# Kernel tuning notes

Measured on AMD Instinct MI355X. Metric: run time of the kernel, lower is better.

## Reference

```python
import math
import jax, jax.numpy as jnp
from jax import lax
import numpy as np

D_MODEL = 1024
BATCH = 16
SEQ = 256
DEPTH = 4
DEC_BATCH = 4
DEC_SEQ = 4096
PAST_LEN = 256

GRID_W = 64
H_A = 4
DK_A = 64
DV_A = 128
H_B = 4
DK_B = 64
DV_B = 128
H_C = 4
DK_C = 128
DV_C = 128
W_A = H_A * DV_A
W_B = H_B * DV_B
W_C = H_C * DV_C
N_DIR = 2
CONV_K = 5
CHUNK = 64
Q_BLOCK = 128
ROPE_BASE = 10000.0
EPS = 1e-6
IN_WIDTHS = (H_A * 2 * DK_A, H_A * 2 * DK_A, W_A, W_A,
             H_B * DK_B, H_B * DK_B, W_B, W_B,
             H_C * DK_C, H_C * DK_C, W_C, W_C, N_DIR * H_C, N_DIR * H_C,
             3 * D_MODEL)
D_IN = sum(IN_WIDTHS)


def rms_norm(x, w):
    xf = x.astype(jnp.float32)
    y = xf * lax.rsqrt(jnp.mean(xf * xf, axis=-1, keepdims=True) + EPS)
    return (y * w.astype(jnp.float32)).astype(x.dtype)


def l2_norm(x):
    xf = x.astype(jnp.float32)
    return (xf * lax.rsqrt(jnp.sum(xf * xf, axis=-1, keepdims=True) + EPS)).astype(x.dtype)


def axial_rope_tables(n_tokens, dim, dtype):
    n_rows = n_tokens // GRID_W
    row = jnp.repeat(jnp.arange(n_rows, dtype=jnp.float32), GRID_W)
    col = jnp.tile(jnp.arange(GRID_W, dtype=jnp.float32), n_rows)
    n_freq = dim // 4
    inv = 1.0 / (ROPE_BASE ** (jnp.arange(n_freq, dtype=jnp.float32) / n_freq))
    ar = row[:, None] * inv
    ac = col[:, None] * inv
    ang = jnp.concatenate([ar, ar, ac, ac], axis=-1)
    return jnp.cos(ang).astype(dtype), jnp.sin(ang).astype(dtype)


def apply_axial_rope(x, cos, sin):
    extra = x.ndim - 3
    c = cos.reshape(cos.shape[:1] + (1,) * extra + cos.shape[1:])
    s = sin.reshape(sin.shape[:1] + (1,) * extra + sin.shape[1:])
    d = x.shape[-1]
    xs = x.reshape(x.shape[:-1] + (2, 2, d // 4))
    rot = jnp.stack([-xs[..., 1, :], xs[..., 0, :]], axis=-2).reshape(x.shape)
    return x * c + rot * s


def depthwise_conv(x, w):
    k, ch = w.shape
    return lax.conv_general_dilated(x, w[:, None, :].astype(x.dtype), (1,), ((k // 2, k // 2),),
                                    dimension_numbers=('NWC', 'WIO', 'NWC'), feature_group_count=ch)


def diff_attention(q, k, v, lam):
    b, t, h, _, d = q.shape
    dv = v.shape[-1]
    nb = t // Q_BLOCK
    qb = jnp.moveaxis(q.reshape(b, nb, Q_BLOCK, h, 2, d), 1, 0)
    scale = d ** -0.5

    def one_block(qi):
        s = jnp.einsum('bqhmd,bshmd->bmhqs', qi, k).astype(jnp.float32) * scale
        p = jax.nn.softmax(s, axis=-1)
        wts = (p[:, 0] - lam * p[:, 1]).astype(v.dtype)
        return jnp.einsum('bhqs,bshe->bqhe', wts, v)

    o = lax.map(one_block, qb)
    return jnp.moveaxis(o, 0, 1).reshape(b, t, h, dv)


def _to_chunks(a):
    b, t = a.shape[:2]
    a = a.reshape((b, t // CHUNK, CHUNK) + a.shape[2:]).astype(jnp.float32)
    return jnp.moveaxis(a, (1, 3), (0, 2))


def _from_chunks(o):
    o = jnp.moveaxis(o, (0, 2), (1, 3))
    return o.reshape((o.shape[0], o.shape[1] * o.shape[2]) + o.shape[3:])


def retention_scan(q, k, v, log_gamma, s0):
    dk = q.shape[-1]
    qc = _to_chunks(q)
    kc = _to_chunks(k) * dk ** -0.5
    vc = _to_chunks(v)
    i = jnp.arange(CHUNK, dtype=jnp.float32)
    rel = i[:, None] - i[None, :]
    causal = rel >= 0
    dmat = jnp.where(causal, jnp.exp(jnp.where(causal, rel, 0.0)[None] * log_gamma[:, None, None]), 0.0)
    q_dec = jnp.exp((i + 1.0)[None] * log_gamma[:, None])
    k_dec = jnp.exp((CHUNK - 1.0 - i)[None] * log_gamma[:, None])
    c_dec = jnp.exp(CHUNK * log_gamma)

    def step(s, inp):
        q_i, k_i, v_i = inp
        intra = jnp.einsum('bhid,bhjd->bhij', q_i, k_i) * dmat
        o = (jnp.einsum('bhij,bhje->bhie', intra, v_i)
             + jnp.einsum('bhid,bhde->bhie', q_i, s) * q_dec[:, :, None])
        s = s * c_dec[:, None, None] + jnp.einsum('bhjd,bhje->bhde', k_i * k_dec[:, :, None], v_i)
        return s, o

    s, o = lax.scan(step, s0.astype(jnp.float32), (qc, kc, vc))
    return _from_chunks(o), s


def gated_delta_scan(q, k, v, g, beta, s0):
    dk = q.shape[-1]
    qc = _to_chunks(q) * dk ** -0.5
    kc = _to_chunks(k)
    vc = _to_chunks(v)
    gc = jnp.cumsum(_to_chunks(g), axis=-1)
    bc = _to_chunks(beta)[..., None]
    kb = kc * bc
    lower = jnp.tril(jnp.ones((CHUNK, CHUNK), dtype=bool))
    strict = jnp.tril(jnp.ones((CHUNK, CHUNK), dtype=jnp.float32), -1)
    decay = jnp.exp(jnp.where(lower, gc[..., :, None] - gc[..., None, :], -jnp.inf))
    a = jnp.einsum('nbhid,nbhjd->nbhij', kb, kc) * decay * strict
    eye = jnp.eye(CHUNK, dtype=jnp.float32)
    t_inv = lax.linalg.triangular_solve(a + eye, jnp.broadcast_to(eye, a.shape), left_side=True,
                                        lower=True, unit_diagonal=True)
    u = jnp.einsum('nbhij,nbhjd->nbhid', t_inv, vc * bc)
    w = jnp.einsum('nbhij,nbhjd->nbhid', t_inv, kb * jnp.exp(gc)[..., None])
    qk = jnp.einsum('nbhid,nbhjd->nbhij', qc, kc) * decay

    def step(s, inp):
        q_i, k_i, u_i, w_i, g_i, qk_i = inp
        v_new = u_i - jnp.einsum('bhcd,bhde->bhce', w_i, s)
        o = (jnp.einsum('bhcd,bhde->bhce', q_i * jnp.exp(g_i)[..., None], s)
             + jnp.einsum('bhij,bhje->bhie', qk_i, v_new))
        g_last = g_i[..., -1:]
        s = s * jnp.exp(g_last)[..., None] + jnp.einsum(
            'bhcd,bhce->bhde', k_i * jnp.exp(g_last - g_i)[..., None], v_new)
        return s, o

    s, o = lax.scan(step, s0.astype(jnp.float32), (qc, kc, u, w, gc, qk))
    return _from_chunks(o), s


def trunk_layer(x, mod, layer_idx, p, rope, ctx):
    b, t, _ = x.shape
    f32 = jnp.float32
    shift, scale, gate = jnp.split(mod, 3, axis=-1)
    h = rms_norm(x, p['norm_w']) * (1.0 + scale) + shift
    proj = h @ p['w_in']
    split_pts = np.cumsum(IN_WIDTHS)[:-1].tolist()
    (aq, ak, av, az, bq, bk, bv, bz, cq, ck, cv, cz, c_beta, c_alpha, merge_logits) = jnp.split(proj, split_pts, axis=-1)

    lam_init = 0.8 - 0.6 * math.exp(-0.3 * layer_idx)
    qa = rms_norm(aq.reshape(b, t, H_A, 2, DK_A), p['qk_norm_w'][0])
    ka = rms_norm(ak.reshape(b, t, H_A, 2, DK_A), p['qk_norm_w'][1])
    va = av.reshape(b, t, H_A, DV_A)
    if rope is not None:
        qa = apply_axial_rope(qa, rope[0], rope[1])
        ka_att = apply_axial_rope(ka, rope[0], rope[1])
    else:
        ka_att = ka
    lv = p['diff_lambda'].astype(f32)
    lam = jnp.exp(jnp.sum(lv[0] * lv[1])) - jnp.exp(jnp.sum(lv[2] * lv[3])) + lam_init
    if ctx is None:
        k_all, v_all = ka_att, va
    else:
        k_all = jnp.concatenate([ka_att, ctx[0].astype(ka_att.dtype)], axis=1)
        v_all = jnp.concatenate([va, ctx[1].astype(va.dtype)], axis=1)
    oa = rms_norm(diff_attention(qa, k_all, v_all, lam), p['subln_w']) * (1.0 - lam_init)
    ya = (oa.reshape(b, t, W_A) * jax.nn.silu(az)) @ p['w_branch'][0]

    qr = bq.reshape(b, t, H_B, DK_B)
    kr = bk.reshape(b, t, H_B, DK_B)
    vr = bv.reshape(b, t, H_B, DV_B)
    if rope is not None:
        qr = apply_axial_rope(qr, rope[0], rope[1])
        kr = apply_axial_rope(kr, rope[0], rope[1])
    log_gamma = jax.nn.log_sigmoid(p['ret_decay'].astype(f32))
    s_ret = jnp.zeros((b, N_DIR, H_B, DK_B, DV_B), f32) if ctx is None else ctx[2]
    or_f, sr_f = retention_scan(qr, kr, vr, log_gamma[0], s_ret[:, 0])
    or_b, sr_b = retention_scan(jnp.flip(qr, 1), jnp.flip(kr, 1), jnp.flip(vr, 1), log_gamma[1], s_ret[:, 1])
    orr = rms_norm((or_f + jnp.flip(or_b, 1)).astype(x.dtype), p['ret_norm_w'])
    yb = (orr.reshape(b, t, W_B) * jax.nn.silu(bz)) @ p['w_branch'][1]

    qkv = jax.nn.silu(depthwise_conv(jnp.concatenate([cq, ck, cv], axis=-1), p['conv_w']))
    cq, ck, cv = jnp.split(qkv, [H_C * DK_C, 2 * H_C * DK_C], axis=-1)
    qd = l2_norm(cq.reshape(b, t, H_C, DK_C))
    kd = l2_norm(ck.reshape(b, t, H_C, DK_C))
    vd = cv.reshape(b, t, H_C, DV_C)
    beta = jax.nn.sigmoid(c_beta.reshape(b, t, N_DIR, H_C).astype(f32))
    g = -jnp.exp(p['gdn_a_log'].astype(f32)) * jax.nn.softplus(
        c_alpha.reshape(b, t, N_DIR, H_C).astype(f32) + p['gdn_dt_bias'].astype(f32))
    s_gdn = jnp.zeros((b, N_DIR, H_C, DK_C, DV_C), f32) if ctx is None else ctx[3]
    od_f, sd_f = gated_delta_scan(qd, kd, vd, g[:, :, 0], beta[:, :, 0], s_gdn[:, 0])
    od_b, sd_b = gated_delta_scan(jnp.flip(qd, 1), jnp.flip(kd, 1), jnp.flip(vd, 1),
                                  jnp.flip(g[:, :, 1], 1), jnp.flip(beta[:, :, 1], 1), s_gdn[:, 1])
    od = rms_norm((od_f + jnp.flip(od_b, 1)).astype(x.dtype), p['gdn_norm_w'])
    yc = (od.reshape(b, t, W_C) * jax.nn.silu(cz)) @ p['w_branch'][2]

    g_a, g_b, g_c = jnp.split(jax.nn.sigmoid(merge_logits), 3, axis=-1)
    y = (g_a * ya + g_b * yb + g_c * yc) @ p['w_out']
    x = x + gate * y
    if ctx is None:
        return x, (ka, va, jnp.stack([sr_f, sr_b], axis=1).astype(x.dtype),
                   jnp.stack([sd_f, sd_b], axis=1).astype(x.dtype))
    return x, None


def setup_inputs(seed: int = 0) -> dict:
    key = jax.random.key(seed)
    ks = jax.random.split(key, 24)
    f32 = jnp.float32

    def nrm(k, shape, s):
        return s * jax.random.normal(k, shape, f32)

    ret_base = 1.0 - 2.0 ** (-5.0 - jnp.arange(H_B, dtype=f32))
    ret_logit = jnp.log(ret_base) - jnp.log1p(-ret_base)
    dt = jnp.exp(jax.random.uniform(ks[20], (DEPTH, N_DIR, H_C), f32, math.log(1e-3), math.log(1e-1)))
    return {
        'x_prompt': nrm(ks[0], (BATCH, SEQ, D_MODEL), 1.0),
        'x_sample': nrm(ks[1], (DEC_BATCH, DEC_SEQ, D_MODEL), 1.0),
        'cache_attn_k': nrm(ks[2], (DEC_BATCH, DEPTH, PAST_LEN, H_A, 2, DK_A), 1.0),
        'cache_attn_v': nrm(ks[3], (DEC_BATCH, DEPTH, PAST_LEN, H_A, DV_A), 1.0),
        'state_ret': nrm(ks[4], (DEC_BATCH, DEPTH, N_DIR, H_B, DK_B, DV_B), 1.0),
        'state_gdn': nrm(ks[5], (DEC_BATCH, DEPTH, N_DIR, H_C, DK_C, DV_C), 0.1),
        'c': nrm(ks[6], (DEC_BATCH, D_MODEL), 1.0),
        'c_ctx': nrm(ks[7], (D_MODEL,), 1.0),
        'norm_w': 1.0 + nrm(ks[8], (DEPTH, D_MODEL), 0.02),
        'w_ada': nrm(ks[9], (DEPTH, D_MODEL, 3 * D_MODEL), 0.5 * D_MODEL ** -0.5),
        'b_ada': nrm(ks[10], (DEPTH, 3 * D_MODEL), 0.01),
        'w_in': nrm(ks[11], (DEPTH, D_MODEL, D_IN), D_MODEL ** -0.5),
# ... rest of the reference not shown
```

## Files before the change

kernel.hip:

```cpp
#include <hip/hip_runtime.h>
#include <hip/hip_cooperative_groups.h>
#include <stdint.h>
#include <cstdio>
namespace cg = cooperative_groups;

typedef unsigned short bf16;
typedef __attribute__((ext_vector_type(8))) short bf16x8;
typedef __attribute__((ext_vector_type(4))) float f32x4;
#define DEV __device__ __forceinline__

constexpr int M_TOT = 20480;
constexpr int M_CTX = 4096;
constexpr float EPS = 1e-6f;

constexpr size_t SZ512 = (size_t)M_TOT * 512 * 2;
constexpr size_t OFF_MOD = 0;
constexpr size_t OFF_CNT = OFF_MOD + 245760;
constexpr size_t OFF_CS = OFF_CNT + 256;
constexpr size_t OFF_WINT = OFF_CS + 8192;
constexpr size_t OFF_WBT = OFF_WINT + 18350080;
constexpr size_t OFF_WOT = OFF_WBT + 3145728;
constexpr size_t OFF_H = OFF_WOT + 2097152;
constexpr size_t OFF_QA = OFF_H + 41943040;
constexpr size_t OFF_KA = OFF_QA + SZ512;
constexpr size_t OFF_AZ = OFF_KA + SZ512;
constexpr size_t OFF_BQ = OFF_AZ + SZ512;
constexpr size_t OFF_BK = OFF_BQ + SZ512 / 2;
constexpr size_t OFF_BV = OFF_BK + SZ512 / 2;
constexpr size_t OFF_BZ = OFF_BV + SZ512;
constexpr size_t OFF_CQ = OFF_BZ + SZ512;
constexpr size_t OFF_CK = OFF_CQ + SZ512;
constexpr size_t OFF_CV = OFF_CK + SZ512;
constexpr size_t OFF_CZ = OFF_CV + SZ512;
constexpr size_t OFF_BA = OFF_CZ + SZ512;
constexpr size_t OFF_VTC = OFF_BA + 1310720;
constexpr size_t OFF_VTL = OFF_VTC + 4194304;
constexpr size_t OFF_KC = OFF_VTL + 17825792;
constexpr size_t OFF_CQ2 = OFF_KC + 1048576;
constexpr size_t OFF_CK2 = OFF_CQ2 + SZ512;
constexpr size_t OFF_U = OFF_CK2 + SZ512;
constexpr size_t OFF_W = OFF_U + 2 * SZ512;
constexpr size_t OFF_QKD = OFF_W + 2 * SZ512;
constexpr size_t OFF_GC = OFF_QKD + 20971520;
constexpr size_t OFF_RU = OFF_GC + 655360;
constexpr size_t OFF_BAR = OFF_RU + 41943040;
constexpr size_t WS_NEED = OFF_BAR + 16384;

constexpr size_t OUT_K = 20971520;
constexpr size_t OUT_V = 29360128;
constexpr size_t OUT_RET = 37748736;
constexpr size_t OUT_GDN = 41943040;

struct Params {
  const float* in[23];
  float* out;
  unsigned char* ws;
};

union U8 {
  uint4 u;
  bf16x8 v;
  uint2 h[2];
  uint32_t w[4];
};

typedef __bf16 bf16v2 __attribute__((ext_vector_type(2)));
DEV bf16 f2bf(float f) { return __builtin_bit_cast(unsigned short, (__bf16)f); }
DEV float bf2f(bf16 b) { return __uint_as_float(((uint32_t)b) << 16); }
DEV uint32_t pack2(float a, float b) { bf16v2 v; v[0] = (__bf16)a; v[1] = (__bf16)b; return __builtin_bit_cast(uint32_t, v); }
DEV float lo2f(uint32_t w) { return __uint_as_float(w << 16); }
DEV float hi2f(uint32_t w) { return __uint_as_float(w & 0xffff0000u); }
DEV float sigm(float x) { return __builtin_amdgcn_rcpf(1.f + __expf(-x)); }
DEV float silu(float x) { return x * __builtin_amdgcn_rcpf(1.f + __expf(-x)); }
DEV f32x4 mfma16(bf16x8 a, bf16x8 b, f32x4 c) { return __builtin_amdgcn_mfma_f32_16x16x32_bf16(a, b, c, 0, 0, 0); }
DEV int raw_tid() { int t = threadIdx.x; asm volatile("" : "+v"(t)); return t; }
DEV int opaque_tid() { return raw_tid() & 255; }
DEV int vhalf() { return __builtin_amdgcn_readfirstlane(raw_tid() >> 8); }
DEV float ex2(float x) { return __builtin_amdgcn_exp2f(x); }
DEV int vperm(int t) { return (t & ~31) + ((t >> 2) & 3) * 8 + ((t >> 4) & 1) * 4 + (t & 3); }
DEV f32x4 zero4() { f32x4 z = {0.f, 0.f, 0.f, 0.f}; return z; }

DEV void phase_mod(const Params& p, float* sm) {
  const int vbid = blockIdx.x * 2 + vhalf(), vnb = gridDim.x * 2;
  const int tid = opaque_tid();
  float* sc = sm;
  float* red = sm + 5120;
  const float* c = p.in[6];
  const float* cctx = p.in[7];
  for (int i = tid; i < 5120; i += 256) {
    int ci = i >> 10, k = i & 1023;
    float v = ci == 0 ? cctx[k] : c[(ci - 1) * 1024 + k];
    sc[i] = silu(v);
  }
  __syncthreads();
  float* mod = (float*)(p.ws + OFF_MOD);
  for (int item = vbid; item < 192; item += vnb) {
    int l = item / 48, jb = item % 48;
    int jj = tid & 63, kq = tid >> 6;
    const float* W = p.in[9] + (size_t)l * 1024 * 3072 + jb * 64 + jj;
    float a0 = 0, a1 = 0, a2 = 0, a3 = 0, a4 = 0;
    for (int k = kq * 256; k < kq * 256 + 256; k++) {
      float w = W[(size_t)k * 3072];
      a0 += sc[k] * w; a1 += sc[1024 + k] * w; a2 += sc[2048 + k] * w; a3 += sc[3072 + k] * w; a4 += sc[4096 + k] * w;
    }
    red[(kq * 5 + 0) * 64 + jj] = a0; red[(kq * 5 + 1) * 64 + jj] = a1; red[(kq * 5 + 2) * 64 + jj] = a2;
    red[(kq * 5 + 3) * 64 + jj] = a3; red[(kq * 5 + 4) * 64 + jj] = a4;
    __syncthreads();
    for (int o = tid; o < 320; o += 256) {
      int ci = o >> 6, j2 = o & 63;
      float s = red[(0 * 5 + ci) * 64 + j2] + red[(1 * 5 + ci) * 64 + j2] + red[(2 * 5 + ci) * 64 + j2] + red[(3 * 5 + ci) * 64 + j2];
      s += p.in[10][l * 3072 + jb * 64 + j2];
      mod[(l * 5 + ci) * 3072 + jb * 64 + j2] = s;
    }
    __syncthreads();
  }
  if (vbid == vnb - 1) {
    float2* cs = (float2*)(p.ws + OFF_CS);
    for (int i = tid; i < 1024; i += 256) {
      int pos = i >> 4, f = i & 15;
      float inv = 1.0f / powf(10000.0f, (float)f / 16.0f);
      float ang = (float)pos * inv;
      cs[i] = make_float2(cosf(ang), sinf(ang));
    }
  }
}

struct CvtT { const float* src; bf16* dst; int ld, k0, c0, nv, dld, r0; };
DEV CvtT cvt_params(const Params& p, int l, int id) {
  CvtT t;
  if (id < 2240) {
    int nt = id >> 4, kt = id & 15;
    int srccol0, nvalid;
    if (nt < 92) { srccol0 = nt * 64; nvalid = 5648 - nt * 64; if (nvalid > 64) nvalid = 64; if (nvalid < 0) nvalid = 0; if (nvalid == 0) srccol0 = 0; }
    else { srccol0 = 5648 + (nt - 92) * 64; nvalid = 64; }
    t.src = p.in[11] + (size_t)l * 1024 * 8720; t.ld = 8720; t.k0 = kt * 64; t.c0 = srccol0; t.nv = nvalid;
    t.dst = (bf16*)(p.ws + OFF_WINT); t.dld = 1024; t.r0 = nt * 64;
  } else if (id < 2624) {
    int q = id - 2240;
    int br = q >> 7, r = q & 127, nt = r >> 3, kt = r & 7;
    t.src = p.in[21] + (size_t)(l * 3 + br) * 512 * 1024; t.ld = 1024; t.k0 = kt * 64; t.c0 = nt * 64; t.nv = 64;
    t.dst = (bf16*)(p.ws + OFF_WBT) + (size_t)br * 1024 * 512; t.dld = 512; t.r0 = nt * 64;
  } else {
    int q = id - 2624;
    int nt = q >> 4, kt = q & 15;
    t.src = p.in[22] + (size_t)l * 1024 * 1024; t.ld = 1024; t.k0 = kt * 64; t.c0 = nt * 64; t.nv = 64;
    t.dst = (bf16*)(p.ws + OFF_WOT); t.dld = 1024; t.r0 = nt * 64;
  }
  return t;
}
DEV void cvt_load(const CvtT& t, float (&v)[16], int tid) {
  const int n = tid & 63, kk = tid >> 6;
#pragma unroll
  for (int i = 0; i < 16; i++) {
    const int k = i * 4 + kk;
    v[i] = (n < t.nv) ? t.src[(size_t)(t.k0 + k) * t.ld + t.c0 + n] : 0.f;
  }
}
DEV void cvt_store(const CvtT& t, const float (&v)[16], float* sm, int tid) {
  {
    const int n = tid & 63, kk = tid >> 6;
#pragma unroll
    for (int i = 0; i < 16; i++) sm[(i * 4 + kk) * 65 + n] = v[i];
  }
  __syncthreads();
  {
    int n = tid >> 2, kc = (tid & 3) * 16;
    U8 a, b;
#pragma unroll
    for (int i = 0; i < 4; i++) {
      a.w[i] = pack2(sm[(kc + 2 * i) * 65 + n], sm[(kc + 2 * i + 1) * 65 + n]);
      b.w[i] = pack2(sm[(kc + 8 + 2 * i) * 65 + n], sm[(kc + 8 + 2 * i + 1) * 65 + n]);
    }
    bf16* d = t.dst + (size_t)(t.r0 + n) * t.dld + t.k0 + kc;
    *(uint4*)d = a.u;
    *(uint4*)(d + 8) = b.u;
  }
  __syncthreads();
}

DEV void phase_cvt(const Params& p, int l, float* sm) {
  const int vbid = blockIdx.x * 2 + vhalf(), vnb = gridDim.x * 2;
  const int tid = opaque_tid();
  int id = vbid;
  if (id >= 2880) return;
  CvtT t = cvt_params(p, l, id);
  float v[16];
  cvt_load(t, v, tid);
  for (; id < 2880; id += vnb) {
    const int nid = id + vnb;
    const CvtT tn = cvt_params(p, l, nid < 2880 ? nid : id);
    float vn[16];
    cvt_load(tn, vn, tid);
    cvt_store(t, v, sm, tid);
    t = tn;
#pragma unroll
    for (int i = 0; i < 16; i++) v[i] = vn[i];
  }
}

DEV void phase_norm(const Params& p, int l) {
  const int vbid = blockIdx.x * 2 + vhalf(), vnb = gridDim.x * 2;
  const int tid = opaque_tid(), lane = tid & 63, wave = tid >> 6;
  const float* mod = (const float*)(p.ws + OFF_MOD);
  const float* nw = p.in[8] + l * 1024;
  bf16* H = (bf16*)(p.ws + OFF_H);
  const int gw = vbid * 4 + wave, nw_tot = vnb * 4;
  auto xrow = [&](int row) -> const float* {
    if (l == 0) return row < M_CTX ? p.in[0] + (size_t)row * 1024 : p.in[1] + (size_t)(row - M_CTX) * 1024;
    return p.out + (size_t)row * 1024;
  };
  float4 v[4];
  if (gw < M_TOT) {
    const float* x = xrow(gw);
#pragma unroll
    for (int i = 0; i < 4; i++) v[i] = *(const float4*)(x + i * 256 + lane * 4);
  }
  for (int row = gw; row < M_TOT; row += nw_tot) {
    float4 vn[4];
    const int nrow = row + nw_tot;
    if (nrow < M_TOT) {
      const float* xn = xrow(nrow);
#pragma unroll
      for (int i = 0; i < 4; i++) vn[i] = *(const float4*)(xn + i * 256 + lane * 4);
    } else {
#pragma unroll
      for (int i = 0; i < 4; i++) vn[i] = make_float4(0.f, 0.f, 0.f, 0.f);
    }
    int ci = row < M_CTX ? 0 : 1 + ((row - M_CTX) >> 12);
    const float* md = mod + (l * 5 + ci) * 3072;
// ... 52 lines not shown
#pragma unroll
  for (int i = 0; i < NT; i++)
    __builtin_amdgcn_global_load_lds((const unsigned*)((const char*)Bt + (bo[i] + (unsigned)kt * 128u)),
                                     (unsigned*)(sb + wave * 1024 + i * 8192), 16, 0, 0);
  __builtin_amdgcn_sched_barrier(0);
}
template <int NT, bool SWAP>
DEV void gemm_compute(f32x4 (&acc)[8][NT], const char* sa, const char* sb, const int (&aoff)[2], const int (&boff)[2]) {
#pragma unroll
  for (int ks = 0; ks < 2; ks++) {
    bf16x8 af[8], bv[NT];
#pragma unroll
    for (int j = 0; j < NT; j++) bv[j] = *(const bf16x8*)(sb + boff[ks] + j * 2048);
#pragma unroll
    for (int i = 0; i < 8; i++) af[i] = *(const bf16x8*)(sa + aoff[ks] + i * 2048);
    __builtin_amdgcn_s_setprio(1);
#pragma unroll
    for (int i = 0; i < 8; i++)
#pragma unroll
      for (int j = 0; j < NT; j++) acc[i][j] = SWAP ? mfma16(bv[j], af[i], acc[i][j]) : mfma16(af[i], bv[j], acc[i][j]);
    __builtin_amdgcn_s_setprio(0);
  }
  __builtin_amdgcn_sched_group_barrier(0x100, 8 + NT, 0);
  __builtin_amdgcn_sched_group_barrier(0x008, 8 * NT, 0);
  __builtin_amdgcn_sched_group_barrier(0x100, 8 + NT, 0);
  __builtin_amdgcn_sched_group_barrier(0x008, 8 * NT, 0);
  __builtin_amdgcn_sched_barrier(0);
}
struct Lds4 { char* a0; char* b0; char* a1; char* b1; };
template <int NT, bool SWAP = false>
DEV void gemm_loop8(f32x4 (&acc)[8][NT], const bf16* __restrict__ A, int lda, const bf16* __restrict__ Bt, int ldb, int K,
                    const Lds4& L) {
  const int tid = raw_tid(), lane = tid & 63, l16 = lane & 15, quad = lane >> 4;
  const int wave = __builtin_amdgcn_readfirstlane(tid >> 6);
  const int wm = wave >> 2, wn = wave & 3;
  unsigned ao[4], bo[4];
#pragma unroll
  for (int i = 0; i < 4; i++) {
    int r, c;
    stage_rc2(wave * 1024 + i * 8192 + lane * 16, r, c);
    ao[i] = (unsigned)(r * lda + c) * 2u;
    bo[i] = (unsigned)(r * ldb + c) * 2u;
  }
  int aoff[2], boff[2];
#pragma unroll
  for (int ks = 0; ks < 2; ks++) {
    aoff[ks] = lds_byte2(wm * 128 + l16, ks * 32 + quad * 8);
    boff[ks] = lds_byte2(wn * NT * 16 + l16, ks * 32 + quad * 8);
  }
  const int nk = K >> 6;
  gemm_stage<NT>(A, Bt, 0, L.a0, L.b0, ao, bo, wave);
  WAIT_V0();
  __syncthreads();
  for (int kt = 0; kt < nk; kt += 2) {
    gemm_stage<NT>(A, Bt, kt + 1, L.a1, L.b1, ao, bo, wave);
    gemm_compute<NT, SWAP>(acc, L.a0, L.b0, aoff, boff);
    WAIT_V0();
    __syncthreads();
    if (kt + 2 < nk) gemm_stage<NT>(A, Bt, kt + 2, L.a0, L.b0, ao, bo, wave);
    gemm_compute<NT, SWAP>(acc, L.a1, L.b1, aoff, boff);
    WAIT_V0();
    __syncthreads();
  }
}

template <int NT>
DEV void zero_acc(f32x4 (&acc)[8][NT]) {
#pragma unroll
  for (int i = 0; i < 8; i++)
#pragma unroll
    for (int j = 0; j < NT; j++) acc[i][j] = zero4();
}

DEV int xcd_compact_bid() {
  const int b = (int)blockIdx.x, n = (int)gridDim.x;
  return ((n & 7) == 0) ? (b & 7) * (n >> 3) + (b >> 3) : b;
}
DEV void phase_proj(const Params& p, int l, const Lds4& L) {
  const int tid = raw_tid(), lane = tid & 63;
  int l16 = lane & 15, quad = lane >> 4;
  const int wave = __builtin_amdgcn_readfirstlane(tid >> 6);
  const int wm = wave >> 2, wn = wave & 3;
  const bf16* H = (const bf16*)(p.ws + OFF_H);
  const bf16* WT = (const bf16*)(p.ws + OFF_WINT);
  const float2* cs = (const float2*)(p.ws + OFF_CS);
  unsigned char* ws = p.ws;
  const int vbx = xcd_compact_bid();
  for (int tile = vbx; tile < 80 * 22; tile += gridDim.x) {
    const int mt = (tile / 88) * 4 + (tile & 3), nt = (tile % 88) >> 2;
    f32x4 acc[8][4];
    zero_acc<4>(acc);
    const int row0 = mt * 256 + wm * 128;
    const int cb = nt * 256 + wn * 64;
    const bool ctx = row0 < M_CTX;
    if (nt == 4 || nt == 5) {
      gemm_loop8<4, false>(acc, H + (size_t)mt * 256 * 1024, 1024, WT + (size_t)nt * 256 * 1024, 1024, 1024, L);
      asm volatile("" : "+v"(l16), "+v"(quad));
      const int c0 = cb - 1024, h = c0 >> 7, dv0 = c0 & 127;
#pragma unroll
      for (int i = 0; i < 8; i++) {
        const int tb = row0 + i * 16 + quad * 4;
#pragma unroll
        for (int j = 0; j < 4; j++) {
          const int dv = dv0 + j * 16 + l16;
          uint2 pk = make_uint2(pack2(acc[i][j][0], acc[i][j][1]), pack2(acc[i][j][2], acc[i][j][3]));
          if (ctx) {
            int b = tb >> 8, t = tb & 255;
            bf16* vt = (bf16*)(ws + OFF_VTC) + ((size_t)(b * 4 + h) * 128 + dv) * 256 + vperm(t);
            *(uint2*)vt = pk;
            float* o = p.out + OUT_V + ((size_t)(b * 4 + l) * 256 + t) * 512 + c0 + j * 16 + l16;
#pragma unroll
            for (int e = 0; e < 4; e++) o[(size_t)e * 512] = acc[i][j][e];
          } else {
            int r = tb - M_CTX, b = r >> 12, t = r & 4095;
            bf16* vt = (bf16*)(ws + OFF_VTL) + ((size_t)(b * 4 + h) * 128 + dv) * 4352 + vperm(t);
            *(uint2*)vt = pk;
          }
        }
      }
      continue;
    }
    gemm_loop8<4, true>(acc, H + (size_t)mt * 256 * 1024, 1024, WT + (size_t)nt * 256 * 1024, 1024, 1024, L);
    asm volatile("" : "+v"(l16), "+v"(quad));
    if (cb < 1024 || (cb >= 2048 && cb < 2560)) {
      const bool isA = cb < 1024;
      const bool isk = isA ? (cb >= 512) : (cb >= 2304);
      float4 wv[4];
#pragma unroll
      for (int j = 0; j < 4; j++) wv[j] = make_float4(1.f, 1.f, 1.f, 1.f);
      if (isA) {
        const float* qkw = p.in[12] + (l * 2 + (isk ? 1 : 0)) * 64 + quad * 4;
#pragma unroll
        for (int j = 0; j < 4; j++) wv[j] = *(const float4*)(qkw + j * 16);
      }
      bf16* dst;
      int dld, c0;
      if (isA) { dst = (bf16*)(ws + (isk ? OFF_KA : OFF_QA)); dld = 512; c0 = cb & 511; }
      else { dst = (bf16*)(ws + (isk ? OFF_BK : OFF_BQ)); dld = 256; c0 = (cb - 2048) & 255; }
      const float post = (isA && !isk) ? 0.18033688011112042f : ((!isA && isk) ? 0.125f : 1.f);
#pragma unroll
      for (int i = 0; i < 8; i++) {
        const int row = row0 + i * 16 + l16;
        float v[4][4];
#pragma unroll
        for (int j = 0; j < 4; j++)
#pragma unroll
          for (int e = 0; e < 4; e++) v[j][e] = acc[i][j][e];
        if (isA) {
          float ss = 0.f;
#pragma unroll
          for (int j = 0; j < 4; j++)
#pragma unroll
            for (int e = 0; e < 4; e++) ss += v[j][e] * v[j][e];
          ss += __shfl_xor(ss, 16);
          ss += __shfl_xor(ss, 32);
          const float rstd = rsqrtf(ss * (1.f / 64.f) + EPS);
#pragma unroll
          for (int j = 0; j < 4; j++) {
            v[j][0] *= rstd * wv[j].x; v[j][1] *= rstd * wv[j].y; v[j][2] *= rstd * wv[j].z; v[j][3] *= rstd * wv[j].w;
          }
          if (isk && ctx) {
            int b = row >> 8, t = row & 255;
            float* o = p.out + OUT_K + ((size_t)(b * 4 + l) * 256 + t) * 512 + c0 + quad * 4;
#pragma unroll
            for (int j = 0; j < 4; j++) *(float4*)(o + j * 16) = make_float4(v[j][0], v[j][1], v[j][2], v[j][3]);
          }
        }
// ... 907 lines not shown
    __builtin_amdgcn_sched_barrier(0);
  };
  auto stage_c = [&](char* sb, int kt) { stage(sb, kt < nkt ? kt : nkt - 1); };
  const bool lagB = wave >= 4;
  bf16x8 pb[2][2];
#pragma unroll
  for (int i = 0; i < 2; i++)
#pragma unroll
    for (int j = 0; j < 2; j++) { U8 z; z.u = make_uint4(0u, 0u, 0u, 0u); pb[i][j] = z.v; }
  __syncthreads();
  stage_c(L.a0, 0);
  stage_c(L.b0, 1);
#define ATTN_STEP(OBJ_CUR, OBJ_PREV, OBJ_NEXT2, KT)                                   \
  asm volatile("s_waitcnt vmcnt(4)" ::: "memory");                                     \
  __builtin_amdgcn_s_barrier();                                                        \
  stage_c(OBJ_NEXT2, (KT) + 2);                                                        \
  if (lagB && (KT) > 0) attn_pv(st, (OBJ_PREV) + 16384, pb, voff);             \
  attn_qk(st, OBJ_CUR, qf, koff, pb);                                                  \
  if (!lagB) attn_pv(st, (OBJ_CUR) + 16384, pb, voff);
  for (int kt = 0; kt < nkt; kt += 4) {
    ATTN_STEP(L.a0, L.b1, L.a1, kt)
    ATTN_STEP(L.b0, L.a0, L.b1, kt + 1)
    ATTN_STEP(L.a1, L.b0, L.a0, kt + 2)
    ATTN_STEP(L.b1, L.a1, L.b0, kt + 3)
  }
#undef ATTN_STEP
  if (lagB) attn_pv(st, L.b1 + 16384, pb, voff);
  WAIT_V0();
  __syncthreads();
  float* X = (float*)((g < 2) ? L.a0 : L.a1) - (g >> 1) * 64 * 132;
#pragma unroll
  for (int qt = 0; qt < 2; qt++) {
    const float inv = (m ? lam : 1.f) / st.Os[qt][0];
#pragma unroll
    for (int dt = 0; dt < 8; dt++)
#pragma unroll
      for (int e = 0; e < 4; e++) st.O[qt][dt][e] *= inv;
  }
  if (m == 1) {
#pragma unroll
    for (int qt = 0; qt < 2; qt++)
#pragma unroll
      for (int dt = 0; dt < 8; dt++)
        *(f32x4*)(X + (g * 32 + qt * 16 + l16) * 132 + dt * 16 + quad * 4) = st.O[qt][dt];
  }
  __syncthreads();
  if (m == 0 && !dry) {
    int rowbase2 = rowbase;
    asm volatile("" : "+s"(rowbase2));
    const bf16* AZ = (const bf16*)(p.ws + OFF_AZ);
    const float* sw = p.in[14] + l * 128;
#pragma unroll
    for (int qt = 0; qt < 2; qt++) {
      float ss = 0.f;
#pragma unroll
      for (int dt = 0; dt < 8; dt++) {
        f32x4 x1 = *(const f32x4*)(X + (g * 32 + qt * 16 + l16) * 132 + dt * 16 + quad * 4);
#pragma unroll
        for (int e = 0; e < 4; e++) {
          float v = st.O[qt][dt][e] - x1[e];
          st.O[qt][dt][e] = v;
          ss += v * v;
        }
      }
      ss += __shfl_xor(ss, 16);
      ss += __shfl_xor(ss, 32);
      const float rstd = rsqrtf(ss * (1.f / 128.f) + EPS) * (1.f - lam_init);
      const size_t rowoff = (size_t)(rowbase2 + g * 32 + qt * 16 + l16) * 512 + h * 128;
#pragma unroll
      for (int dt = 0; dt < 8; dt++) {
        const int dv = dt * 16 + quad * 4;
        float4 w4 = *(const float4*)(sw + dv);
        uint2 z = *(const uint2*)(AZ + rowoff + dv);
        uint2 o2;
        o2.x = pack2(st.O[qt][dt][0] * rstd * w4.x * lo2f(z.x), st.O[qt][dt][1] * rstd * w4.y * hi2f(z.x));
        o2.y = pack2(st.O[qt][dt][2] * rstd * w4.z * lo2f(z.y), st.O[qt][dt][3] * rstd * w4.w * hi2f(z.y));
        *(uint2*)(QA + rowoff + dv) = o2;
      }
    }
  }
}

template <int NT>
DEV void merge_tile(const Params& p, const Lds4& L, int mt, int ncol0) {
  const int tid = raw_tid(), lane = tid & 63;
  int l16 = lane & 15, quad = lane >> 4;
  const int wave = __builtin_amdgcn_readfirstlane(tid >> 6);
  const int wm = wave >> 2, wn = wave & 3;
  const bf16* H = (const bf16*)(p.ws + OFF_H);
  const bf16* WG = (const bf16*)(p.ws + OFF_WINT) + (size_t)5888 * 1024;
  const bf16* WB = (const bf16*)(p.ws + OFF_WBT);
  bf16* MG = (bf16*)(p.ws + OFF_U);
  uint32_t* gpl0 = (uint32_t*)(L.b0 + 16384);
  uint32_t* gpl1 = (uint32_t*)(L.b1 + 16384);
  f32x4 tot[8][NT];
  zero_acc<NT>(tot);
#pragma unroll 1
  for (int br = 0; br < 3; br++) {
    uint32_t gp[8][NT][2];
    {
      f32x4 acc[8][NT];
      zero_acc<NT>(acc);
      gemm_loop8<NT, true>(acc, H + (size_t)mt * 256 * 1024, 1024, WG + (size_t)(br * 1024 + ncol0) * 1024, 1024, 1024, L);
#pragma unroll
      for (int i = 0; i < 8; i++)
#pragma unroll
        for (int j = 0; j < NT; j++) {
          gp[i][j][0] = pack2(sigm(acc[i][j][0]), sigm(acc[i][j][1]));
          gp[i][j][1] = pack2(sigm(acc[i][j][2]), sigm(acc[i][j][3]));
        }
      if (NT == 2) {
#pragma unroll
        for (int i = 4; i < 8; i++)
#pragma unroll
          for (int j = 0; j < NT; j++) {
            uint32_t* gpl = (i < 6) ? gpl0 : gpl1;
            gpl[(((i - 4) & 1) * 4 + j * 2 + 0) * 512 + tid] = gp[i][j][0];
            gpl[(((i - 4) & 1) * 4 + j * 2 + 1) * 512 + tid] = gp[i][j][1];
          }
      }
    }
    {
      const bf16* A = (const bf16*)(p.ws + (br == 0 ? OFF_QA : (br == 1 ? OFF_BV : OFF_CQ)));
      f32x4 acc[8][NT];
      zero_acc<NT>(acc);
      gemm_loop8<NT, true>(acc, A + (size_t)mt * 256 * 512, 512, WB + (size_t)(br * 1024 + ncol0) * 512, 512, 512, L);
      if (NT == 2) {
#pragma unroll
        for (int i = 4; i < 8; i++)
#pragma unroll
          for (int j = 0; j < NT; j++) {
            const uint32_t* gpl = (i < 6) ? gpl0 : gpl1;
            gp[i][j][0] = gpl[(((i - 4) & 1) * 4 + j * 2 + 0) * 512 + tid];
            gp[i][j][1] = gpl[(((i - 4) & 1) * 4 + j * 2 + 1) * 512 + tid];
          }
      }
#pragma unroll
      for (int i = 0; i < 8; i++)
#pragma unroll
        for (int j = 0; j < NT; j++) {
          tot[i][j][0] += lo2f(gp[i][j][0]) * acc[i][j][0];
          tot[i][j][1] += hi2f(gp[i][j][0]) * acc[i][j][1];
          tot[i][j][2] += lo2f(gp[i][j][1]) * acc[i][j][2];
          tot[i][j][3] += hi2f(gp[i][j][1]) * acc[i][j][3];
        }
    }
  }
  asm volatile("" : "+v"(l16), "+v"(quad));
  const int row0 = mt * 256 + wm * 128, col0 = ncol0 + wn * NT * 16;
#pragma unroll
  for (int i = 0; i < 8; i++) {
    bf16* d = MG + (size_t)(row0 + i * 16 + l16) * 1024 + col0 + quad * 4;
#pragma unroll
    for (int j = 0; j < NT; j++) *(uint2*)(d + j * 16) = make_uint2(pack2(tot[i][j][0], tot[i][j][1]), pack2(tot[i][j][2], tot[i][j][3]));
  }
}
DEV void phase_merge(const Params& p, int l, const Lds4& L) {
  const int vbx = xcd_compact_bid();
  for (int tile = vbx; tile < 512; tile += gridDim.x) merge_tile<2>(p, L, tile >> 3, (tile & 7) * 128);
  for (int t = vbx; t < 256; t += gridDim.x) merge_tile<1>(p, L, 64 + (t >> 4), (t & 15) * 64);
}

template <int NT>
DEV void out_tile(const Params& p, int l, const Lds4& L, int mt, int ncol0) {
  const int tid = raw_tid(), lane = tid & 63;
  int l16 = lane & 15, quad = lane >> 4;
  const int wave = __builtin_amdgcn_readfirstlane(tid >> 6);
  const int wm = wave >> 2, wn = wave & 3;
  const bf16* MG = (const bf16*)(p.ws + OFF_U);
  const bf16* WO = (const bf16*)(p.ws + OFF_WOT);
  const float* mod = (const float*)(p.ws + OFF_MOD);
  f32x4 acc[8][NT];
  zero_acc<NT>(acc);
  gemm_loop8<NT, true>(acc, MG + (size_t)mt * 256 * 1024, 1024, WO + (size_t)ncol0 * 1024, 1024, 1024, L);
  asm volatile("" : "+v"(l16), "+v"(quad));
  const int row0 = mt * 256 + wm * 128, col0 = ncol0 + wn * NT * 16;
  const int ci = row0 < M_CTX ? 0 : 1 + ((row0 - M_CTX) >> 12);
  const float* gate = mod + (l * 5 + ci) * 3072 + 2048 + col0 + quad * 4;
  float4 gv[NT];
#pragma unroll
  for (int j = 0; j < NT; j++) gv[j] = *(const float4*)(gate + j * 16);
#pragma unroll
  for (int i = 0; i < 8; i++) {
    const int row = row0 + i * 16 + l16;
    const float* xs;
    if (l == 0) xs = row < M_CTX ? p.in[0] + (size_t)row * 1024 : p.in[1] + (size_t)(row - M_CTX) * 1024;
    else xs = p.out + (size_t)row * 1024;
    float* xo = p.out + (size_t)row * 1024 + col0 + quad * 4;
    xs += col0 + quad * 4;
#pragma unroll
    for (int j = 0; j < NT; j++) {
      const float4 xv = *(const float4*)(xs + j * 16);
      float4 o;
      o.x = xv.x + gv[j].x * acc[i][j][0]; o.y = xv.y + gv[j].y * acc[i][j][1];
      o.z = xv.z + gv[j].z * acc[i][j][2]; o.w = xv.w + gv[j].w * acc[i][j][3];
      *(float4*)(xo + j * 16) = o;
    }
  }
}
DEV void phase_out(const Params& p, int l, const Lds4& L) {
  const int vbx = xcd_compact_bid();
  for (int tile = vbx; tile < 512; tile += gridDim.x) out_tile<2>(p, l, L, tile >> 3, (tile & 7) * 128);
  for (int t = vbx; t < 256; t += gridDim.x) out_tile<1>(p, l, L, 64 + (t >> 4), (t & 15) * 64);
}


#define XB_TMO      128
#define XB_XCNT(j)  (256  + 64 * (j))
#define XB_XSUB(j)  (1280 + 64 * (j))
#define XB_XGEN(j)  (2304 + 64 * (j))
#define XB_TOP      3328
#define XB_TOPGEN   3392
#define XCD_BAR_WORDS 3456
#define XB_SPIN_CAP (1u << 18)
#define LAS __attribute__((address_space(3)))
DEV unsigned xb_ld(unsigned* p) { return __hip_atomic_load(p, __ATOMIC_RELAXED, __HIP_MEMORY_SCOPE_AGENT); }
DEV unsigned xb_add(unsigned* p, unsigned v) { return __hip_atomic_fetch_add(p, v, __ATOMIC_RELAXED, __HIP_MEMORY_SCOPE_AGENT); }
DEV unsigned xb_xcc_id() { return (unsigned)__builtin_amdgcn_s_getreg((3 << 11) | 20) & 0xFu; }
#define XB_SPIN(cond, bar) do { unsigned _sp = 0; while (cond) { __builtin_amdgcn_s_sleep(1); \
    if ((++_sp & 255u) == 0u) { if (xb_ld(&(bar)[XB_TMO])) break; if (_sp > XB_SPIN_CAP) { atomicAdd(&(bar)[XB_TMO], 1u); break; } } } } while (0)
struct XcdBarrier { unsigned* bar; unsigned x; volatile LAS unsigned* st; };
DEV XcdBarrier xcd_barrier_post(unsigned* bar, volatile LAS unsigned* st) {
  XcdBarrier b; b.bar = bar; b.x = xb_xcc_id(); b.st = st;
  if (threadIdx.x == 0) (void)xb_add(&bar[XB_XCNT(b.x)], 1u);
  return b;
}
DEV void xcd_barrier_complete(unsigned* bar, unsigned x, unsigned& nloc, unsigned& nx) {
  const unsigned G = gridDim.x * gridDim.y * gridDim.z;
  unsigned sum, cnt, mine, sp = 0u;
  for (;;) {
    sum = 0u; cnt = 0u; mine = 0u;
#pragma unroll
    for (unsigned j = 0; j < 16; ++j) { const unsigned c = xb_ld(&bar[XB_XCNT(j)]); sum += c; cnt += (c > 0u) ? 1u : 0u; mine = (j == x) ? c : mine; }
    if (sum == G) break;
    __builtin_amdgcn_s_sleep(1);
    if ((++sp & 255u) == 0u) { if (xb_ld(&bar[XB_TMO])) break; if (sp > XB_SPIN_CAP) { atomicAdd(&bar[XB_TMO], 1u); break; } }
  }
  nloc = mine > 0u ? mine : 1u; nx = cnt > 0u ? cnt : 1u;
}
DEV void xcd_barrier(const XcdBarrier& b) {
  asm volatile("s_waitcnt vmcnt(0)" ::: "memory");
  __syncthreads();
  if (threadIdx.x == 0) {
    unsigned* bar = b.bar;
    __builtin_amdgcn_s_waitcnt(0);
    unsigned nloc = b.st[0], nx = b.st[1];
    if (nloc == 0u) { xcd_barrier_complete(bar, b.x, nloc, nx); b.st[0] = nloc; b.st[1] = nx; }
    const unsigned old = xb_add(&bar[XB_XSUB(b.x)], 1u);
    const unsigned gen = old / nloc;
    if (old + 1u == (gen + 1u) * nloc) {
      __builtin_amdgcn_fence(__ATOMIC_RELEASE, "agent");
      asm volatile("s_waitcnt vmcnt(0)" ::: "memory");
      const unsigned og = xb_add(&bar[XB_TOP], 1u);
      const unsigned tg = og / nx;
      if (og + 1u == (tg + 1u) * nx) xb_add(&bar[XB_TOPGEN], 1u);
      else XB_SPIN(xb_ld(&bar[XB_TOPGEN]) == tg, bar);
      __builtin_amdgcn_fence(__ATOMIC_ACQUIRE, "agent");
      xb_add(&bar[XB_XGEN(b.x)], 1u);
      asm volatile("s_waitcnt vmcnt(0)" ::: "memory");
    } else {
      XB_SPIN(xb_ld(&bar[XB_XGEN(b.x)]) == gen, bar);
      __builtin_amdgcn_fence(__ATOMIC_ACQUIRE, "agent");
      asm volatile("s_waitcnt vmcnt(0)" ::: "memory");
    }
  }
  __syncthreads();
}

#define DUP_PROJ 0
#define DUP_MERGE 0
#define DUP_CHAIN 0
#define DUP_PREP 0
#define DUP_SYNC 0
#define DUP_NORM 0
#define DUP_POST 0
#if DUP_SYNC
#define GSYNC() do { xcd_barrier(xb); xcd_barrier(xb); } while (0)
#else
#define GSYNC() xcd_barrier(xb)
#endif
#define DUP_ATTN 0
__global__ void __launch_bounds__(512, 2) fwd_megakernel(Params p) {
  cg::grid_group grid = cg::this_grid();
  __shared__ __attribute__((aligned(1024))) unsigned char smA0[40960];
  __shared__ __attribute__((aligned(1024))) unsigned char smB0[36864];
  __shared__ __attribute__((aligned(1024))) unsigned char smA1[40960];
  __shared__ __attribute__((aligned(1024))) unsigned char smB1[36864];
  __shared__ int s_item;
  __shared__ uint4 xb_words;
  const int hv = vhalf();
  bf16* sm = (bf16*)(hv ? smA1 : smA0);
  bf16* smB = (bf16*)(hv ? smB1 : smB0);
  Lds4 L4;
  L4.a0 = (char*)smA0; L4.b0 = (char*)smB0; L4.a1 = (char*)smA1; L4.b1 = (char*)smB1;
  float* smf = (float*)sm;
  const int vbid = blockIdx.x * 2 + hv, vnb = gridDim.x * 2;
  const int vbidc = xcd_compact_bid() * 2 + hv;
  if (threadIdx.x == 0) xb_words = make_uint4(0u, 0u, 0u, 0u);
  __syncthreads();
  XcdBarrier xb = xcd_barrier_post((unsigned*)(p.ws + OFF_BAR), (volatile LAS unsigned*)&xb_words);
  phase_mod(p, smf);
  grid.sync();
#pragma unroll 1
  for (int l0 = 0; l0 < 4; l0++) {
    int l = l0;
    asm volatile("" : "+s"(l));
    {
      int reps = 1 + DUP_NORM;
      asm volatile("" : "+s"(reps));
#pragma unroll 1
      for (int r = 0; r < reps; r++) { phase_norm(p, l); phase_cvt(p, l, smf); }
    }
    GSYNC();
    {
      int reps = 1 + DUP_PROJ;
      asm volatile("" : "+s"(reps));
#pragma unroll 1
      for (int r = 0; r < reps; r++) phase_proj(p, l, L4);
    }
    GSYNC();
    int nxtq = 0;
    if (raw_tid() == 0) nxtq = atomicAdd((int*)(p.ws + OFF_BAR + 14336) + 8 + l, 1);
    for (;;) {
      __syncthreads();
      if (raw_tid() == 0) s_item = nxtq;
      __syncthreads();
      const int q = __builtin_amdgcn_readfirstlane(s_item);
      if (q >= 1280) break;
      if (raw_tid() == 0) nxtq = atomicAdd((int*)(p.ws + OFF_BAR + 14336) + 8 + l, 1);
      const int it = q * 2 + hv;
      if (it < 1280) gdn_prep_item(p, l, it, sm, smB);
      else ret_prep_item(p, l, it - 1280, sm);
    }
    GSYNC();
    {
      int reps = 1 + DUP_CHAIN;
      asm volatile("" : "+s"(reps));
#pragma unroll 1
      for (int r = 0; r < reps; r++)
        for (int it = vbidc; it < 640; it += vnb) gdn_chain_item(p, l, it, sm, smB);
    }
    for (int it = vbidc + 640; it < 1280; it += vnb) ret_scan_item(p, l, it - 640);
#if DUP_ATTN
    {
      int reps = 2;
      asm volatile("" : "+s"(reps));
#pragma unroll 1
      for (int r = 0; r < reps; r++) {
        const int dry = (r + 1 < reps) ? 1 : 0;
        for (;;) {
          __syncthreads();
          if (raw_tid() == 0) s_item = atomicAdd((int*)(p.ws + OFF_BAR + 14336) + l * 2 + dry, 1);
          __syncthreads();
          const int it = __builtin_amdgcn_readfirstlane(s_item);
          if (it >= 640) break;
          attn_item8(p, l, it, L4, dry);
        }
      }
    }
#else
    for (;;) {
      __syncthreads();
      if (raw_tid() == 0) s_item = atomicAdd((int*)(p.ws + OFF_BAR + 14336) + l, 1);
      __syncthreads();
      const int it = __builtin_amdgcn_readfirstlane(s_item);
      if (it >= 640) break;
      attn_item8(p, l, it, L4, 0);
    }
#endif
    GSYNC();
    {
      int reps = 1 + DUP_POST;
      asm volatile("" : "+s"(reps));
#pragma unroll 1
      for (int r = 0; r < reps; r++) {
        const int dry = (r + 1 < reps) ? 1 : 0;
        for (int it = vbid; it < 1280; it += vnb) ret_post_item(p, l, it, sm, smB, dry);
        phase_gdn_post(p, l, dry);
      }
    }
    GSYNC();
    {
      int reps = 1 + DUP_MERGE;
      asm volatile("" : "+s"(reps));
#pragma unroll 1
      for (int r = 0; r < reps; r++) phase_merge(p, l, L4);
    }
    GSYNC();
    phase_out(p, l, L4);
    GSYNC();
  }
}

extern "C" void kernel_launch(void* const* d_in, const int* in_sizes, int n_in, void* d_out, int out_size, void* d_ws,
                              size_t ws_size, hipStream_t stream) {
  static int grid_blocks = 0;
  if (!grid_blocks) {
    int dev = 0, cus = 0, per_cu = 0;
    (void)hipGetDevice(&dev);
    (void)hipDeviceGetAttribute(&cus, hipDeviceAttributeMultiprocessorCount, dev);
    (void)hipOccupancyMaxActiveBlocksPerMultiprocessor(&per_cu, fwd_megakernel, 512, 0);
    if (per_cu > 1) per_cu = 1;
    if (per_cu < 1) per_cu = 1;
    grid_blocks = cus * per_cu;
  }
  if (ws_size < WS_NEED) {
    fprintf(stderr, "workspace too small: %zu < %zu\n", ws_size, (size_t)WS_NEED);
    return;
  }
  Params p{};
  for (int i = 0; i < 23; i++) p.in[i] = (const float*)d_in[i];
  p.out = (float*)d_out;
  p.ws = (unsigned char*)d_ws;
  (void)hipMemsetAsync((unsigned char*)d_ws + OFF_BAR, 0, 16384, stream);
  void* args[] = {&p};
  hipError_t e = hipLaunchCooperativeKernel((const void*)fwd_megakernel, dim3(grid_blocks), dim3(512), args, 0, stream);
  if (e != hipSuccess) fprintf(stderr, "cooperative launch failed: %s (grid %d)\n", hipGetErrorString(e), grid_blocks);
}
```

Baseline: 5.737 ms.

## Double-buffer converted weights and prefetch next layer's conversion during attention phase

Adds a second workspace weight set alternating by layer parity, so the fp32-to-bf16 transposed conversion of layer l+1 weights is done as dynamically scheduled work after the attention items of layer l, rather than in its own phase before the projection. The per-layer norm phase now converts only for layer 0, which removes conversion work from the serial norm→proj critical path. It also drops the prefetched atomic counter in the prep loop and fetches the next item in place. This costs extra workspace memory and adds conversion bandwidth contention inside the attention phase.

```diff
diff --git a/kernel.hip b/kernel.hip
--- a/kernel.hip
+++ b/kernel.hip
@@ -44,7 +44,9 @@
 constexpr size_t OFF_GC = OFF_QKD + 20971520;
 constexpr size_t OFF_RU = OFF_GC + 655360;
 constexpr size_t OFF_BAR = OFF_RU + 41943040;
-constexpr size_t WS_NEED = OFF_BAR + 16384;
+constexpr size_t OFF_W2 = OFF_BAR + 16384;
+constexpr size_t WS_NEED = OFF_W2 + 23592960;
+constexpr size_t WSET_WBT = 18350080, WSET_WOT = 18350080 + 3145728;
 
 constexpr size_t OUT_K = 20971520;
 constexpr size_t OUT_V = 29360128;
@@ -78,6 +80,7 @@
 DEV int vhalf() { return __builtin_amdgcn_readfirstlane(raw_tid() >> 8); }
 DEV float ex2(float x) { return __builtin_amdgcn_exp2f(x); }
 DEV int vperm(int t) { return (t & ~31) + ((t >> 2) & 3) * 8 + ((t >> 4) & 1) * 4 + (t & 3); }
+DEV unsigned char* wset(const Params& p, int l) { return p.ws + ((l & 1) ? OFF_W2 : OFF_WINT); }
 DEV f32x4 zero4() { f32x4 z = {0.f, 0.f, 0.f, 0.f}; return z; }
 
 DEV void phase_mod(const Params& p, float* sm) {
@@ -134,17 +137,17 @@
     if (nt < 92) { srccol0 = nt * 64; nvalid = 5648 - nt * 64; if (nvalid > 64) nvalid = 64; if (nvalid < 0) nvalid = 0; if (nvalid == 0) srccol0 = 0; }
     else { srccol0 = 5648 + (nt - 92) * 64; nvalid = 64; }
     t.src = p.in[11] + (size_t)l * 1024 * 8720; t.ld = 8720; t.k0 = kt * 64; t.c0 = srccol0; t.nv = nvalid;
-    t.dst = (bf16*)(p.ws + OFF_WINT); t.dld = 1024; t.r0 = nt * 64;
+    t.dst = (bf16*)wset(p, l); t.dld = 1024; t.r0 = nt * 64;
   } else if (id < 2624) {
     int q = id - 2240;
     int br = q >> 7, r = q & 127, nt = r >> 3, kt = r & 7;
     t.src = p.in[21] + (size_t)(l * 3 + br) * 512 * 1024; t.ld = 1024; t.k0 = kt * 64; t.c0 = nt * 64; t.nv = 64;
-    t.dst = (bf16*)(p.ws + OFF_WBT) + (size_t)br * 1024 * 512; t.dld = 512; t.r0 = nt * 64;
+    t.dst = (bf16*)(wset(p, l) + WSET_WBT) + (size_t)br * 1024 * 512; t.dld = 512; t.r0 = nt * 64;
   } else {
     int q = id - 2624;
     int nt = q >> 4, kt = q & 15;
     t.src = p.in[22] + (size_t)l * 1024 * 1024; t.ld = 1024; t.k0 = kt * 64; t.c0 = nt * 64; t.nv = 64;
-    t.dst = (bf16*)(p.ws + OFF_WOT); t.dld = 1024; t.r0 = nt * 64;
+    t.dst = (bf16*)(wset(p, l) + WSET_WOT); t.dld = 1024; t.r0 = nt * 64;
   }
   return t;
 }
@@ -363,7 +366,7 @@
   const int wave = __builtin_amdgcn_readfirstlane(tid >> 6);
   const int wm = wave >> 2, wn = wave & 3;
   const bf16* H = (const bf16*)(p.ws + OFF_H);
-  const bf16* WT = (const bf16*)(p.ws + OFF_WINT);
+  const bf16* WT = (const bf16*)wset(p, l);
   const float2* cs = (const float2*)(p.ws + OFF_CS);
   unsigned char* ws = p.ws;
   const int vbx = xcd_compact_bid();
@@ -1437,14 +1440,14 @@
 }
 
 template <int NT>
-DEV void merge_tile(const Params& p, const Lds4& L, int mt, int ncol0) {
+DEV void merge_tile(const Params& p, int l, const Lds4& L, int mt, int ncol0) {
   const int tid = raw_tid(), lane = tid & 63;
   int l16 = lane & 15, quad = lane >> 4;
   const int wave = __builtin_amdgcn_readfirstlane(tid >> 6);
   const int wm = wave >> 2, wn = wave & 3;
   const bf16* H = (const bf16*)(p.ws + OFF_H);
-  const bf16* WG = (const bf16*)(p.ws + OFF_WINT) + (size_t)5888 * 1024;
-  const bf16* WB = (const bf16*)(p.ws + OFF_WBT);
+  const bf16* WG = (const bf16*)wset(p, l) + (size_t)5888 * 1024;
+  const bf16* WB = (const bf16*)(wset(p, l) + WSET_WBT);
   bf16* MG = (bf16*)(p.ws + OFF_U);
   uint32_t* gpl0 = (uint32_t*)(L.b0 + 16384);
   uint32_t* gpl1 = (uint32_t*)(L.b1 + 16384);
@@ -1512,8 +1515,8 @@
 }
 DEV void phase_merge(const Params& p, int l, const Lds4& L) {
   const int vbx = xcd_compact_bid();
-  for (int tile = vbx; tile < 512; tile += gridDim.x) merge_tile<2>(p, L, tile >> 3, (tile & 7) * 128);
-  for (int t = vbx; t < 256; t += gridDim.x) merge_tile<1>(p, L, 64 + (t >> 4), (t & 15) * 64);
+  for (int tile = vbx; tile < 512; tile += gridDim.x) merge_tile<2>(p, l, L, tile >> 3, (tile & 7) * 128);
+  for (int t = vbx; t < 256; t += gridDim.x) merge_tile<1>(p, l, L, 64 + (t >> 4), (t & 15) * 64);
 }
 
 template <int NT>
@@ -1523,7 +1526,7 @@
   const int wave = __builtin_amdgcn_readfirstlane(tid >> 6);
   const int wm = wave >> 2, wn = wave & 3;
   const bf16* MG = (const bf16*)(p.ws + OFF_U);
-  const bf16* WO = (const bf16*)(p.ws + OFF_WOT);
+  const bf16* WO = (const bf16*)(wset(p, l) + WSET_WOT);
   const float* mod = (const float*)(p.ws + OFF_MOD);
   f32x4 acc[8][NT];
   zero_acc<NT>(acc);
@@ -1664,7 +1667,7 @@
       int reps = 1 + DUP_NORM;
       asm volatile("" : "+s"(reps));
 #pragma unroll 1
-      for (int r = 0; r < reps; r++) { phase_norm(p, l); phase_cvt(p, l, smf); }
+      for (int r = 0; r < reps; r++) { phase_norm(p, l); if (l == 0) phase_cvt(p, l, smf); }
     }
     GSYNC();
     {
@@ -1674,15 +1677,12 @@
       for (int r = 0; r < reps; r++) phase_proj(p, l, L4);
     }
     GSYNC();
-    int nxtq = 0;
-    if (raw_tid() == 0) nxtq = atomicAdd((int*)(p.ws + OFF_BAR + 14336) + 8 + l, 1);
     for (;;) {
       __syncthreads();
-      if (raw_tid() == 0) s_item = nxtq;
+      if (raw_tid() == 0) s_item = atomicAdd((int*)(p.ws + OFF_BAR + 14336) + 8 + l, 1);
       __syncthreads();
       const int q = __builtin_amdgcn_readfirstlane(s_item);
       if (q >= 1280) break;
-      if (raw_tid() == 0) nxtq = atomicAdd((int*)(p.ws + OFF_BAR + 14336) + 8 + l, 1);
       const int it = q * 2 + hv;
       if (it < 1280) gdn_prep_item(p, l, it, sm, smB);
       else ret_prep_item(p, l, it - 1280, sm);
@@ -1723,6 +1723,19 @@
       attn_item8(p, l, it, L4, 0);
     }
 #endif
+    if (l < 3) {
+      for (;;) {
+        __syncthreads();
+        if (raw_tid() == 0) s_item = atomicAdd((int*)(p.ws + OFF_BAR + 14336) + 12 + l, 1);
+        __syncthreads();
+        const int q = __builtin_amdgcn_readfirstlane(s_item);
+        if (q >= 1440) break;
+        const CvtT ct = cvt_params(p, l + 1, q * 2 + hv);
+        float cv[16];
+        cvt_load(ct, cv, opaque_tid());
+        cvt_store(ct, cv, smf, opaque_tid());
+      }
+    }
     GSYNC();
     {
       int reps = 1 + DUP_POST;
```

New measurement: 5.669 ms. About the same (-1.2%).
